# Performance work log

Measured on AMD Instinct MI355X. Metric: run time of the kernel, lower is better.

## Reference

```python
"""Two-layer hybrid decoder trunk with parallel head groups (Hymba-style) and adaLN conditioning.

Each layer is one mixer sub-layer with sandwich RMSNorm and adaLN shift/scale/gate from c:
  h   = RMSNorm_pre(x) * (1 + scale(c)) + shift(c)
  u   = h @ W_in                    (one combined projection, columns split among all head groups)
  y   = concat[FoX(8 heads), RWKV-7(4 heads), MultiPool(4 groups)] * SiLU(gate cols)
  x   = x + gate(c) * RMSNorm_post(y @ W_out)
All mixers are causal (position t reads positions <= t).

Inputs:  x (BATCH, SEQ, D_MODEL) float32, c (BATCH, D_MODEL) float32, per-layer weights stacked on a
         leading DEPTH axis.
Output:  (BATCH, SEQ, D_MODEL)
"""
import jax, jax.numpy as jnp
from jax import lax
import numpy as np

D_MODEL = 1024
BATCH = 8
SEQ = 4096
DEPTH = 2

HEAD_DIM = 64
FOX_HEADS = 8
FOX_W = FOX_HEADS * HEAD_DIM
RWKV_HEADS = 4
RWKV_W = RWKV_HEADS * HEAD_DIM
POOL_GROUPS = 4
POOL_GROUP_DIM = 64
POOL_W = POOL_GROUPS * POOL_GROUP_DIM
POOL_WINDOWS = (2, 4, 8, 16)
D_MIX = FOX_W + RWKV_W + POOL_W
RWKV_DECAY_RANK = 64
RWKV_ICL_RANK = 64
RWKV_SHIFT_W = 3 * RWKV_W + RWKV_DECAY_RANK + RWKV_ICL_RANK
Q_BLOCK = 128
NORM_EPS = 1e-6
RWKV_GN_EPS = 64e-5
DECAY_SCALE = float(np.exp(-0.5))
IN_SPLITS = (FOX_W, FOX_W, FOX_W, FOX_HEADS, RWKV_SHIFT_W, POOL_W, D_MIX)
D_IN = int(sum(IN_SPLITS))
IN_IDX = [int(i) for i in np.cumsum(IN_SPLITS)[:-1]]
RWKV_IDX = [int(i) for i in np.cumsum((RWKV_W, RWKV_W, RWKV_W, RWKV_DECAY_RANK))]


def rms_norm(z, g):
    zf = z.astype(jnp.float32)
    y = zf * lax.rsqrt(jnp.mean(zf * zf, axis=-1, keepdims=True) + NORM_EPS)
    return (y * g.astype(jnp.float32)).astype(z.dtype)


def token_shift(z):
    return jnp.pad(z, ((0, 0), (1, 0), (0, 0)))[:, :-1]


def fox_attention(q, k, v, f_logit, q_gain, k_gain, f_bias):
    """Forgetting attention: softmax(q k^T / sqrt(d) + cum[t] - cum[s]) over s <= t, 128-query blocks."""
    B, S, _ = q.shape

    def heads(z):
        return z.reshape(B, S, FOX_HEADS, HEAD_DIM).transpose(0, 2, 1, 3)

    qh = rms_norm(heads(q), q_gain).astype(jnp.float32) * (HEAD_DIM ** -0.5)
    kh = rms_norm(heads(k), k_gain).astype(jnp.float32)
    vh = heads(v).astype(jnp.float32)
    log_f = jax.nn.log_sigmoid((f_logit + f_bias).astype(jnp.float32))
    cum = jnp.cumsum(log_f, axis=1).transpose(0, 2, 1)
    outs = []
    for i in range(S // Q_BLOCK):
        q0 = i * Q_BLOCK
        L = q0 + Q_BLOCK
        s = jnp.einsum('bhqd,bhkd->bhqk', qh[:, :, q0:L], kh[:, :, :L])
        s = s + cum[:, :, q0:L, None] - cum[:, :, None, :L]
        causal = jnp.arange(L)[None, :] <= (q0 + jnp.arange(Q_BLOCK))[:, None]
        p = jax.nn.softmax(jnp.where(causal, s, -jnp.inf), axis=-1)
        outs.append(jnp.einsum('bhqk,bhkd->bhqd', p, vh[:, :, :L]))
    o = jnp.concatenate(outs, axis=2)
    return o.transpose(0, 2, 1, 3).reshape(B, S, FOX_W).astype(q.dtype)


def rwkv7_time_mix(z, mu, w0, w2, a0, a2, k_k, k_a, r_k, ln_g, ln_b):
    """RWKV-7 time mixing on the projected columns z (B,S,RWKV_SHIFT_W).
    State S (per head, N_v x N_k): S_t = S_{t-1} (diag(w_t) - kk^T (a*kk)) + v_t^T k_t ; o_t = S_t r_t."""
    B, S, _ = z.shape
    zf = z.astype(jnp.float32)
    zf = zf + (token_shift(zf) - zf) * mu.astype(jnp.float32)
    r, k, v, wd, ad = jnp.split(zf, RWKV_IDX, axis=-1)
    log_w = -DECAY_SCALE * jax.nn.sigmoid(w0 + jnp.tanh(wd) @ w2)
    a = jax.nn.sigmoid(a0 + ad @ a2)
    kk = (k * k_k).reshape(B, S, RWKV_HEADS, HEAD_DIM)
    kk = kk / jnp.maximum(jnp.linalg.norm(kk, axis=-1, keepdims=True), 1e-12)
    k = k * (1.0 + (a - 1.0) * k_a)

    def hd(t):
        return t.reshape(B, S, RWKV_HEADS, HEAD_DIM)

    rh, kh, vh, ah = hd(r), hd(k), hd(v), hd(a)
    wh = jnp.exp(hd(log_w))
    xs = tuple(t.transpose(1, 0, 2, 3) for t in (rh, wh, kh, vh, kk, ah))

    def step(state, inp):
        r_t, w_t, k_t, v_t, kk_t, a_t = inp
        sa = jnp.einsum('bhij,bhj->bhi', state, -kk_t)
        state = (state * w_t[:, :, None, :]
                 + sa[..., :, None] * (kk_t * a_t)[:, :, None, :]
                 + v_t[..., :, None] * k_t[:, :, None, :])
        return state, jnp.einsum('bhij,bhj->bhi', state, r_t)

    state0 = jnp.zeros((B, RWKV_HEADS, HEAD_DIM, HEAD_DIM), jnp.float32)
    _, o = lax.scan(step, state0, xs)
    o = o.transpose(1, 0, 2, 3)
    mean = jnp.mean(o, axis=-1, keepdims=True)
    var = jnp.mean(jnp.square(o - mean), axis=-1, keepdims=True)
    o = ((o - mean) * lax.rsqrt(var + RWKV_GN_EPS)).reshape(B, S, RWKV_W) * ln_g + ln_b
    bonus = jnp.sum(rh * kh * r_k, axis=-1, keepdims=True) * vh
    return (o + bonus.reshape(B, S, RWKV_W)).astype(z.dtype)


def trailing_mean(z, w):
    """Mean of z over positions max(0, t-w+1)..t via cumulative sums; z (B,S,C)."""
    S = z.shape[1]
    cs = jnp.pad(jnp.cumsum(z, axis=1), ((0, 0), (1, 0), (0, 0)))
    upper = cs[:, 1:]
    lower = jnp.pad(cs, ((0, 0), (w - 1, 0), (0, 0)))[:, :S]
    count = jnp.minimum(jnp.arange(S) + 1, w).astype(jnp.float32)
    return (upper - lower) / count[None, :, None]


def multiscale_pool(p, pool_w, pool_scale):
    """PoolFormer-style causal pooling: group g uses window POOL_WINDOWS[g]; (mean - token), per-group linear, per-channel scale."""
    B, S, _ = p.shape
    pf = p.astype(jnp.float32).reshape(B, S, POOL_GROUPS, POOL_GROUP_DIM)
    pooled = jnp.stack([trailing_mean(pf[:, :, g], w) - pf[:, :, g]
                        for g, w in enumerate(POOL_WINDOWS)], axis=2)
    y = jnp.einsum('bsgc,gcd->bsgd', pooled, pool_w.astype(jnp.float32))
    return (y.reshape(B, S, POOL_W) * pool_scale).astype(p.dtype)


def setup_inputs(seed: int = 0) -> dict:
    key = jax.random.key(seed)
    ks = jax.random.split(key, 24)
    nrm = lambda k, shape: jax.random.normal(k, shape, jnp.float32)
    L, D = DEPTH, D_MODEL
    return {
        "x": nrm(ks[0], (BATCH, SEQ, D)),
        "c": nrm(ks[1], (BATCH, D)),
        "ada_w": nrm(ks[2], (L, D, 3 * D)) * D ** -0.5,
        "ada_b": nrm(ks[3], (L, 3 * D)) * 0.02,
        "norm_pre": 1.0 + 0.05 * nrm(ks[4], (L, D)),
        "norm_post": 1.0 + 0.05 * nrm(ks[5], (L, D)),
        "w_in": nrm(ks[6], (L, D, D_IN)) * D ** -0.5,
        "fox_q_gain": 1.0 + 0.05 * nrm(ks[7], (L, HEAD_DIM)),
        "fox_k_gain": 1.0 + 0.05 * nrm(ks[8], (L, HEAD_DIM)),
        "fox_f_bias": 2.0 + 0.5 * nrm(ks[9], (L, FOX_HEADS)),
        "rwkv_mu": jax.random.uniform(ks[10], (L, RWKV_SHIFT_W), jnp.float32),
        "rwkv_w0": 0.5 * nrm(ks[11], (L, RWKV_W)),
        "rwkv_w2": nrm(ks[12], (L, RWKV_DECAY_RANK, RWKV_W)) * 0.1,
        "rwkv_a0": 0.1 * nrm(ks[13], (L, RWKV_W)),
        "rwkv_a2": nrm(ks[14], (L, RWKV_ICL_RANK, RWKV_W)) * 0.1,
        "rwkv_k_k": 0.85 + 0.05 * nrm(ks[15], (L, RWKV_W)),
        "rwkv_k_a": 1.0 + 0.05 * nrm(ks[16], (L, RWKV_W)),
        "rwkv_r_k": 0.1 * nrm(ks[17], (L, RWKV_HEADS, HEAD_DIM)),
        "rwkv_ln_g": 1.0 + 0.05 * nrm(ks[18], (L, RWKV_W)),
        "rwkv_ln_b": 0.02 * nrm(ks[19], (L, RWKV_W)),
        "pool_w": nrm(ks[20], (L, POOL_GROUPS, POOL_GROUP_DIM, POOL_GROUP_DIM)) * POOL_GROUP_DIM ** -0.5,
        "pool_scale": 1.0 + 0.1 * nrm(ks[21], (L, POOL_W)),
        "w_out": nrm(ks[22], (L, D_MIX, D)) * D_MIX ** -0.5,
    }


def reference(x, c, ada_w, ada_b, norm_pre, norm_post, w_in, fox_q_gain, fox_k_gain, fox_f_bias,
              rwkv_mu, rwkv_w0, rwkv_w2, rwkv_a0, rwkv_a2, rwkv_k_k, rwkv_k_a, rwkv_r_k,
              rwkv_ln_g, rwkv_ln_b, pool_w, pool_scale, w_out):
    for l in range(DEPTH):
        mod = jax.nn.silu(c) @ ada_w[l] + ada_b[l]
        shift, scale, gate = jnp.split(mod[:, None, :], 3, axis=-1)
        h = rms_norm(x, norm_pre[l]) * (1.0 + scale) + shift
        u = h @ w_in[l]
        q, k, v, f_logit, z_rwkv, p_pool, g = jnp.split(u, IN_IDX, axis=-1)
        y_fox = fox_attention(q, k, v, f_logit, fox_q_gain[l], fox_k_gain[l], fox_f_bias[l])
        y_rwkv = rwkv7_time_mix(z_rwkv, rwkv_mu[l], rwkv_w0[l], rwkv_w2[l], rwkv_a0[l], rwkv_a2[l],
                                rwkv_k_k[l], rwkv_k_a[l], rwkv_r_k[l], rwkv_ln_g[l], rwkv_ln_b[l])
        y_pool = multiscale_pool(p_pool, pool_w[l], pool_scale[l])
        y = jnp.concatenate([y_fox, y_rwkv, y_pool], axis=-1) * jax.nn.silu(g)
        x = x + gate * rms_norm(y @ w_out[l], norm_post[l])
    return x
```

## Files before the change

kernel.hip:

```cpp
#include <hip/hip_runtime.h>
#include <hip/hip_bf16.h>
#include <cstdio>
#include <cstdint>

constexpr int NB = 8, SEQ = 4096, DM = 1024, MTOK = NB * SEQ, NL = 2;
constexpr int D_IN = 3720, NU = 3840;
constexpr int UQ = 0, UK = 512, UV = 1024, UR = 1536  , UP = 2432  , UG = 2688  , UF = 3712  ;
constexpr int SQ = 0, SF = 1536, SR = 1544, SP = 2440, SG = 2696;
constexpr float C2 = 0.125f * 1.4426950408889634f;
constexpr float LOG2E = 1.4426950408889634f;
constexpr float DECAY_SCALE = 0.6065306597126334f;

typedef unsigned short bf16_t;
typedef short bf16x8 __attribute__((ext_vector_type(8)));
typedef float f32x4 __attribute__((ext_vector_type(4)));
typedef unsigned u32x4 __attribute__((ext_vector_type(4)));
typedef unsigned u32x2 __attribute__((ext_vector_type(2)));

__device__ __forceinline__ unsigned f2bf(float f) { unsigned u = __builtin_bit_cast(unsigned, f); return (u + 0x7fffu + ((u >> 16) & 1u)) >> 16; }
__device__ __forceinline__ unsigned pk2(float lo, float hi) { return f2bf(lo) | (f2bf(hi) << 16); }
__device__ __forceinline__ float bf2f(unsigned short b) { return __builtin_bit_cast(float, (unsigned)b << 16); }
__device__ __forceinline__ float bflo(unsigned w) { return __builtin_bit_cast(float, w << 16); }
__device__ __forceinline__ float bfhi(unsigned w) { return __builtin_bit_cast(float, w & 0xffff0000u); }
__device__ __forceinline__ float sigmoidf_(float x) { return 1.f / (1.f + __expf(-x)); }
__device__ __forceinline__ float siluf_(float x) { return x / (1.f + __expf(-x)); }
__device__ __forceinline__ float wave_sum(float v) {
#pragma unroll
    for (int o = 1; o < 64; o <<= 1) v += __shfl_xor(v, o);
    return v;
}

__device__ __forceinline__ int otid() { int t = threadIdx.x; asm volatile("" : "+v"(t)); return t; }

constexpr size_t MiB = 1u << 20;
constexpr size_t WS_CTL = 0;
constexpr size_t WS_MOD = 1 * MiB;
constexpr size_t WS_WT = 2 * MiB;
constexpr size_t WS_WOT = 18 * MiB;
constexpr size_t WS_CB = 22 * MiB;
constexpr size_t WS_XN = 24 * MiB;
constexpr size_t WS_O32 = 24 * MiB;
constexpr size_t WS_BON = 23 * MiB;
constexpr size_t WS_PA = 56 * MiB;
constexpr size_t WS_Y = 88 * MiB;
constexpr size_t WS_U = 152 * MiB;
constexpr size_t WS_Z = 152 * MiB;
constexpr size_t WS_CHK = 392 * MiB;
constexpr int CHK_B = 24576;
constexpr int NCHK = SEQ / 32;
constexpr size_t WS_END = 488 * MiB;
constexpr size_t CTL_ZERO_BYTES = 65536;
constexpr int CW_ATTQ = 8192;
constexpr int CW_BAR = 1024;

struct Params {
    const float *x, *c, *ada_w, *ada_b, *norm_pre, *norm_post, *w_in, *q_gain, *k_gain, *f_bias, *mu, *w0, *w2, *a0, *a2, *k_k, *k_a, *r_k, *ln_g, *ln_b,
        *pool_w, *pool_scale, *w_out;
    float* out;
    unsigned char* ws;
};


#define LAS __attribute__((address_space(3)))
constexpr int NTHREADS = 512;
constexpr int LDS_BYTES = 147456;
constexpr int MISC_OFF = LDS_BYTES - 128;

#define XB_TMO      128
#define XB_XCNT(j)  (256  + 64 * (j))
#define XB_XSUB(j)  (1280 + 64 * (j))
#define XB_XGEN(j)  (2304 + 64 * (j))
#define XB_TOP      3328
#define XB_TOPGEN   3392
#define XCD_BAR_WORDS 3456
#define XB_SPIN_CAP (1u << 18)
__device__ __forceinline__ unsigned xb_ld(unsigned* p)              { return __hip_atomic_load(p, __ATOMIC_RELAXED, __HIP_MEMORY_SCOPE_AGENT); }
__device__ __forceinline__ unsigned xb_add(unsigned* p, unsigned v) { return __hip_atomic_fetch_add(p, v, __ATOMIC_RELAXED, __HIP_MEMORY_SCOPE_AGENT); }
__device__ __forceinline__ unsigned xb_xcc_id() { return (unsigned)__builtin_amdgcn_s_getreg((3 << 11) | 20) & 0xFu; }
#define XB_SPIN(cond, bar) do { unsigned _sp = 0; while (cond) { __builtin_amdgcn_s_sleep(1); \
    if ((++_sp & 255u) == 0u) { if (xb_ld(&(bar)[XB_TMO])) break; if (_sp > XB_SPIN_CAP) { atomicAdd(&(bar)[XB_TMO], 1u); break; } } } } while (0)
struct XcdBarrier { unsigned* bar; unsigned x; volatile LAS unsigned* st; };
__device__ __forceinline__ XcdBarrier xcd_barrier_post(unsigned* bar, volatile LAS unsigned* st) {
    XcdBarrier b; b.bar = bar; b.x = xb_xcc_id(); b.st = st;
    if (threadIdx.x == 0) (void)xb_add(&bar[XB_XCNT(b.x)], 1u);
    return b;
}
__device__ __forceinline__ void xcd_barrier_complete(unsigned* bar, unsigned x, unsigned& nloc, unsigned& nx) {
    const unsigned G = gridDim.x * gridDim.y * gridDim.z;
    unsigned sum, cnt, mine, sp = 0u;
    for (;;) {
        sum = 0u; cnt = 0u; mine = 0u;
// ... 288 lines not shown
__device__ __forceinline__ float max2f(float a,float b){float r;asm("v_max_f32_e32 %0, %1, %2":"=v"(r):"v"(a),"v"(b));return r;}
__device__ __forceinline__ float fadd_s(float a,float b){float r;asm("v_add_f32_e32 %0, %1, %2":"=v"(r):"v"(a),"v"(b));return r;}
__device__ __forceinline__ float fsub_s(float a,float b){float r;asm("v_sub_f32_e32 %0, %1, %2":"=v"(r):"v"(a),"v"(b));return r;}
typedef float f32x4v __attribute__((ext_vector_type(4))); typedef float f32x2_t __attribute__((ext_vector_type(2))); typedef __bf16 bf16x2_t __attribute__((ext_vector_type(2)));
__device__ __forceinline__ unsigned cvtpk_s(float lo,float hi){f32x2_t v={lo,hi};bf16x2_t b=__builtin_convertvector(v,bf16x2_t);return __builtin_bit_cast(unsigned,b);}
#define WAIT_BAR(N) asm volatile("s_waitcnt vmcnt(" #N ") lgkmcnt(0)\n\ts_barrier":::"memory")

__device__ __forceinline__ void qkt(f32x16&p0,f32x16&p1,const char*Kslot,const bf16x8*qr,int r32,int hi){
  const char*kb=Kslot+hi*1024+r32*16;
  #pragma unroll
  for(int d0=0;d0<4;++d0){
    const bf16x8 b0=*reinterpret_cast<const bf16x8*>(kb+d0*2048);
    const bf16x8 b1=*reinterpret_cast<const bf16x8*>(kb+d0*2048+512);
    p0=__builtin_amdgcn_mfma_f32_32x32x16_bf16(b0,qr[d0],p0,0,0,0);p1=__builtin_amdgcn_mfma_f32_32x32x16_bf16(b1,qr[d0],p1,0,0,0);}
}
typedef __attribute__((address_space(3))) const char* lds_cptr;
typedef short v4i16_t __attribute__((ext_vector_type(4)));
__device__ __forceinline__ void kload8(bf16x8*kf,lds_cptr kp){
  kf[0]=*(const __attribute__((address_space(3))) bf16x8*)(kp);      kf[1]=*(const __attribute__((address_space(3))) bf16x8*)(kp+512);
  kf[2]=*(const __attribute__((address_space(3))) bf16x8*)(kp+2048); kf[3]=*(const __attribute__((address_space(3))) bf16x8*)(kp+2560);
  kf[4]=*(const __attribute__((address_space(3))) bf16x8*)(kp+4096); kf[5]=*(const __attribute__((address_space(3))) bf16x8*)(kp+4608);
  kf[6]=*(const __attribute__((address_space(3))) bf16x8*)(kp+6144); kf[7]=*(const __attribute__((address_space(3))) bf16x8*)(kp+6656);
}
__device__ __forceinline__ void kload2(bf16x8*kf,lds_cptr kp,int j){ kf[2*j]=*(const __attribute__((address_space(3))) bf16x8*)(kp+j*2048); kf[2*j+1]=*(const __attribute__((address_space(3))) bf16x8*)(kp+j*2048+512); }
__device__ __forceinline__ s16x4 vtr(lds_cptr p){ return __builtin_bit_cast(s16x4,__builtin_amdgcn_ds_read_tr16_b64_v4i16((__attribute__((address_space(3))) v4i16_t*)p)); }
__device__ __forceinline__ float rowmax(const f32x16&p0,const f32x16&p1){
  float a=max3f(p0[0],p0[1],p1[0]),b=max3f(p0[2],p0[3],p1[1]);a=max3f(a,p1[2],p1[3]);
  #pragma unroll
  for(int r=4;r<16;r+=4){a=max3f(a,p0[r],p0[r+1]);b=max3f(b,p0[r+2],p0[r+3]);a=max3f(a,p1[r],p1[r+1]);b=max3f(b,p1[r+2],p1[r+3]);}
  const float m=max2f(a,b);
  auto rr=__builtin_amdgcn_permlane32_swap(__float_as_uint(m),__float_as_uint(m),false,false);
  return max2f(__uint_as_float(rr[0]),__uint_as_float(rr[1]));
}
__device__ __forceinline__ void pv(f32x16*o,int vb,bf16x8 pa0,bf16x8 pa1,bf16x8 pa2,bf16x8 pa3){
  #pragma unroll
  for(int d0=0;d0<2;++d0){s16x4 lo[4],hi[4];
    #pragma unroll
    for(int ks=0;ks<4;++ks){
      asm volatile("ds_read_b64_tr_b16 %0,%1 offset:%c2":"=&v"(lo[ks]):"v"(vb),"i"(d0*4096+ks*1024):"memory");
      asm volatile("ds_read_b64_tr_b16 %0,%1 offset:%c2":"=&v"(hi[ks]):"v"(vb),"i"(d0*4096+ks*1024+512):"memory");}
    asm volatile("s_waitcnt lgkmcnt(0)":::"memory");SBAR();
    #define PK(k) (bf16x8){lo[k][0],lo[k][1],lo[k][2],lo[k][3],hi[k][0],hi[k][1],hi[k][2],hi[k][3]}
    o[d0]=__builtin_amdgcn_mfma_f32_32x32x16_bf16(pa0,PK(0),o[d0],0,0,0);
    o[d0]=__builtin_amdgcn_mfma_f32_32x32x16_bf16(pa1,PK(1),o[d0],0,0,0);
    o[d0]=__builtin_amdgcn_mfma_f32_32x32x16_bf16(pa2,PK(2),o[d0],0,0,0);
    o[d0]=__builtin_amdgcn_mfma_f32_32x32x16_bf16(pa3,PK(3),o[d0],0,0,0);
    #undef PK
  }
}

#ifndef ATTN_STORE16
#define ATTN_STORE16(p,v) (*(u32x4*)(p)=(v))
#endif
template<int THRL> __device__ __forceinline__ void attn_unit(int b,int h,int qb,const bf16*Q,const bf16*__restrict__ K,const bf16*__restrict__ V,const bf16*Gt,const float*CBg,bf16*O,char*shm){
  int tid_=threadIdx.x; asm volatile("":"+v"(tid_)); const int tid=tid_,lane=tid&63,r32=lane&31,hi=lane>>5; const int wid=__builtin_amdgcn_readfirstlane(tid>>6);
  const long rowbase=(long)b*SEQ; const int q0=qb*QB;
  const bf16*Qw=Q+(rowbase+q0+wid*QBLK)*DM+h*D;
  const bf16*Kh=K+rowbase*DM+h*D,*Vh=V+rowbase*DM+h*D;
  const unsigned lds0=(unsigned)(uintptr_t)shm;
  float*wsf=(float*)(shm+LDS_WS)+wid*64;
  const bf16*ksrc=Kh+(long)lane*DM+wid*8;
  const bf16*vsrc=Vh+(long)(16*(wid&3)+(lane>>2))*DM+(wid>>2)*32+(lane&3)*8;
  const unsigned kdst=lds0+LDS_K+wid*1024, vdst=lds0+LDS_V+wid*1024;
  #define DMA_K(t,slot) glds16(ksrc+(long)(t)*KVBLK*DM,(unsigned)__builtin_amdgcn_readfirstlane(kdst+(slot)))
  #define DMA_V(t,slot) glds16(vsrc+(long)(t)*KVBLK*DM,(unsigned)__builtin_amdgcn_readfirstlane(vdst+(slot)))
  const int vb0=(int)(lds0+LDS_V)+((lane>>4)&1)*32+(lane&3)*8+(4*hi+((lane&15)>>2))*64;
  const char*Kbase=shm+LDS_K; bf16x8 kf[8];
  const lds_cptr shm3=(lds_cptr)shm; const lds_cptr kp0=shm3+LDS_K+hi*1024+r32*16; const lds_cptr vp0=shm3+LDS_V+((lane>>4)&1)*32+(lane&3)*8+(4*hi+((lane&15)>>2))*64;
  const int NT=(q0+QB)/KVBLK;
  { const float*cbsrc=CBg+((long)b*NHEAD+h)*SEQ; float*cbl=(float*)(shm+LDS_CB);
    #pragma unroll
    for(int i=0;i<2;++i){ const int e=(i*512+tid)*4; if(e<q0+QB){ const f32x4v v=*reinterpret_cast<const f32x4v*>(cbsrc+e); *reinterpret_cast<f32x4v*>(cbl+e)=v; } } }
  DMA_K(0,0);DMA_V(0,0);DMA_K(1,SLOTB);
  bf16x8 qr[4];
  #pragma unroll
  for(int d0=0;d0<4;++d0)qr[d0]=*reinterpret_cast<const bf16x8*>(&Qw[(long)r32*DM+d0*16+hi*8]);
  float mhat=0.f,l_reg=0.f;f32x16 o[2];o[0]=f32x16{};o[1]=f32x16{};
  const int qrel=wid*QBLK+r32;
  #define CMASK(P0,P1,t) do{int jb_=(t)-(NT-4); if(jb_>=0)cmask(P0,P1,jb_,qrel,hi);}while(0)
  bool resc=false; f32x16 pA0,pA1,pB0,pB1;
  #define START(P0,P1) do{ const float rm=rowmax(P0,P1); resc=false; \
    { const float dl=__builtin_fmaxf(rm,-16.f); mhat=fadd_s(mhat,dl); mh2=cbq+mhat; \
      _Pragma("unroll") for(int r=0;r<16;++r){P0[r]=fsub_s(P0[r],dl);P1[r]=fsub_s(P1[r],dl);} } \
    _Pragma("unroll") for(int r=0;r<16;++r)P0[r]=__builtin_amdgcn_exp2f(P0[r]); }while(0)
  #define RESC() do{ if(resc){ asm volatile("s_waitcnt lgkmcnt(0)":::"memory"); \
      _Pragma("unroll") for(int d_=0;d_<2;++d_) _Pragma("unroll") for(int r=0;r<16;++r)o[d_][r]*=wsf[crow(r,hi)]; } }while(0)
  int sl_prev=0,sl_cur=0,sl_next=SLOTB;
  #define ROT() do{sl_prev=sl_cur;sl_cur=sl_next;sl_next=(sl_next==(NSLOT-1)*SLOTB)?0:sl_next+SLOTB;}while(0)
  DMA_K(2,2*SLOTB);
  WAIT_BAR(3);
  const lds_cptr cbp=(lds_cptr)shm+LDS_CB+hi*16;
  const float cbq=*(const __attribute__((address_space(3))) float*)((lds_cptr)shm+LDS_CB+4*(q0+wid*QBLK+r32));
  float mh2=cbq;
  #define CBINIT(P0,P1,t) do{ _Pragma("unroll") for(int g_=0;g_<4;++g_){ \
      const f32x4v c0_=*(const __attribute__((address_space(3))) f32x4v*)(cbp+(t)*256+g_*32), c1_=*(const __attribute__((address_space(3))) f32x4v*)(cbp+(t)*256+g_*32+128); \
      _Pragma("unroll") for(int i_=0;i_<4;++i_){P0[4*g_+i_]=c0_[i_]-mh2;P1[4*g_+i_]=c1_[i_]-mh2;} } }while(0)
  CBINIT(pA0,pA1,0);
  qkt(pA0,pA1,Kbase,qr,r32,hi);asm volatile("s_nop 15\n\ts_nop 7":"+v"(pA0),"+v"(pA1));CMASK(pA0,pA1,0);
  START(pA0,pA1);
  _Pragma("unroll") for(int r=0;r<16;++r)pA1[r]=__builtin_amdgcn_exp2f(pA1[r]);
  CBINIT(pB0,pB1,1);
  WAIT_BAR(0);
  DMA_K(3,0);DMA_V(1,SLOTB);
  ROT();
  kload8(kf,kp0+sl_cur);
  WAIT_BAR(2);
  s16x4 vlo[8],vhi[8]; u32x4 pw0,pw1,pw2,pw3;
  #define PKW(P,B) cvtpk_s(P[B],P[B+1])
  #define PAF(k) __builtin_bit_cast(bf16x8,pw##k)
  #define VFR(i) (bf16x8){vlo[i][0],vlo[i][1],vlo[i][2],vlo[i][3],vhi[i][0],vhi[i][1],vhi[i][2],vhi[i][3]}
  #define PIN(x) asm volatile("":"+v"(x))
  #define MX3(a,b,c) __builtin_fmaxf(__builtin_fmaxf((a),(b)),(c))
  #define GAPA(MF,A0,A1,A2,A3,W0,W1,PW) do{ MF; sacc+=A0; sacc+=A1; sacc+=A2; sacc+=A3; PIN(sacc); W0; W1; PIN(PW); SBAR(); }while(0)
  #define EX(v) __builtin_amdgcn_exp2f(v)
  #define GAPB(MF,X,B,PN,CBO) do{ MF; X[B]=EX(X[B]); X[B+1]=EX(X[B+1]); X[B+2]=EX(X[B+2]); X[B+3]=EX(X[B+3]); PIN(X); \
    { const f32x4v c_=*(const __attribute__((address_space(3))) f32x4v*)(cbn_+(CBO)); PN[B]=c_[0]-mh2; PN[B+1]=c_[1]-mh2; PN[B+2]=c_[2]-mh2; PN[B+3]=c_[3]-mh2; PIN(PN); } SBAR(); }while(0)
  #define VRD(i) do{ vlo[i]=vtr(vp_+(((i)>>2)*4096+((i)&3)*1024)); vhi[i]=vtr(vp_+(((i)>>2)*4096+((i)&3)*1024+512)); }while(0)
  #define KRD(G,j) do{ if(G){ kload2(kf,kp0+sl_next,j); SBAR(); } }while(0)
  #define STEP(C0,C1,P0,P1,t,GK,GV,GL) do{ SBAR(); \
    const lds_cptr vp_=vp0+sl_prev; \
    VRD(0); SBAR(); float sacc=(P0[0]+P0[1]); \
    GAPA(C0=__builtin_amdgcn_mfma_f32_32x32x16_bf16(kf[0],qr[0],C0,0,0,0), P0[2],P0[3],P0[4],P0[5],     pw0[0]=PKW(P0,0), pw0[1]=PKW(P0,2), pw0); \
    VRD(4); SBAR(); GAPA(C1=__builtin_amdgcn_mfma_f32_32x32x16_bf16(kf[1],qr[0],C1,0,0,0), P0[6],P0[7],P0[8],P0[9],     pw0[2]=PKW(P0,4), pw0[3]=PKW(P0,6), pw0); \
    VRD(1); SBAR(); GAPA(C0=__builtin_amdgcn_mfma_f32_32x32x16_bf16(kf[2],qr[1],C0,0,0,0),   P0[10],P0[11],P0[12],P0[13], pw1[0]=PKW(P0,8), pw1[1]=PKW(P0,10), pw1); \
    VRD(5); SBAR(); GAPA(C1=__builtin_amdgcn_mfma_f32_32x32x16_bf16(kf[3],qr[1],C1,0,0,0),   P0[14],P0[15],P1[0],P1[1],   pw1[2]=PKW(P0,12),pw1[3]=PKW(P0,14), pw1); \
    VRD(2); SBAR(); GAPA(C0=__builtin_amdgcn_mfma_f32_32x32x16_bf16(kf[4],qr[2],C0,0,0,0),   P1[2],P1[3],P1[4],P1[5],     pw2[0]=PKW(P1,0), pw2[1]=PKW(P1,2), pw2); \
    VRD(6); SBAR(); GAPA(C1=__builtin_amdgcn_mfma_f32_32x32x16_bf16(kf[5],qr[2],C1,0,0,0),   P1[6],P1[7],P1[8],P1[9],     pw2[2]=PKW(P1,4), pw2[3]=PKW(P1,6), pw2); \
    VRD(3); SBAR(); GAPA(C0=__builtin_amdgcn_mfma_f32_32x32x16_bf16(kf[6],qr[3],C0,0,0,0),   P1[10],P1[11],P1[12],P1[13], pw3[0]=PKW(P1,8), pw3[1]=PKW(P1,10), pw3); \
    VRD(7); SBAR(); GAPA(C1=__builtin_amdgcn_mfma_f32_32x32x16_bf16(kf[7],qr[3],C1,0,0,0),   P1[14],P1[15],0.f,0.f,       pw3[2]=PKW(P1,12),pw3[3]=PKW(P1,14), pw3); \
    l_reg+=sacc; \
    if(GK){DMA_K((t)+3,sl_cur);} if(GV){DMA_V((t)+1,sl_next);} \
    CMASK(C0,C1,t); \
    { float a=MX3(C0[0],C0[1],C1[0]),b=MX3(C0[2],C0[3],C1[1]); a=MX3(a,C1[2],C1[3]); \
      _Pragma("unroll") for(int r=4;r<16;r+=4){a=MX3(a,C0[r],C0[r+1]);b=MX3(b,C0[r+2],C0[r+3]);a=MX3(a,C1[r],C1[r+1]);b=MX3(b,C1[r+2],C1[r+3]);} \
      float rm=__builtin_fmaxf(a,b); { auto rr=__builtin_amdgcn_permlane32_swap(__float_as_uint(rm),__float_as_uint(rm),false,false); rm=__builtin_fmaxf(__uint_as_float(rr[0]),__uint_as_float(rr[1])); } \
      resc=false; \
      if(__builtin_expect(__any(rm>(float)THRL),0)){ const float dl=__builtin_fmaxf(rm,0.f); mhat+=dl; \
        _Pragma("unroll") for(int r=0;r<16;++r){C0[r]-=dl;C1[r]-=dl;} \
        mh2=cbq+mhat; \
        const float f=__builtin_amdgcn_exp2f(-dl); l_reg*=f; if(hi==0)wsf[r32]=f; resc=true; } } \
    SBAR(); \
    const lds_cptr cbn_=cbp+((t)+1)*256;                      \
    GAPB(o[0]=__builtin_amdgcn_mfma_f32_32x32x16_bf16(PAF(0),VFR(0),o[0],0,0,0), C0,0, P0,0); \
    GAPB(o[1]=__builtin_amdgcn_mfma_f32_32x32x16_bf16(PAF(0),VFR(4),o[1],0,0,0), C0,4, P0,32); \
// ... 12 lines not shown
    STEP(pA0,pA1,pB0,pB1,t+1,true,true,true);   WAIT_BAR(2); RESC(); ROT();
  }
  #undef CMASK
  #define CMASK(P0,P1,t) do{int jb_=(t)-(NT-4); if(jb_>=0)cmask(P0,P1,jb_,qrel,hi);}while(0)
  #define ENDW(tt) do{ if((tt)+3<NT){WAIT_BAR(2);} else if((tt)+2<NT){WAIT_BAR(1);} else {WAIT_BAR(0);} }while(0)
  for(;t+1<NT;t+=2){
    STEP(pB0,pB1,pA0,pA1,t,(t+3<NT),(t+1<NT),(t+1<NT));       ENDW(t);   RESC(); ROT();
    STEP(pA0,pA1,pB0,pB1,t+1,(t+4<NT),(t+2<NT),(t+2<NT));     ENDW(t+1); RESC(); ROT();
  }
  STEP(pB0,pB1,pA0,pA1,NT-1,false,false,false); RESC();
  { float sacc=pB0[0]+pB0[1]; _Pragma("unroll") for(int r=2;r<16;++r)sacc+=pB0[r]; _Pragma("unroll") for(int r=0;r<16;++r)sacc+=pB1[r]; l_reg+=sacc;
    pw0=(u32x4){PKW(pB0,0),PKW(pB0,2),PKW(pB0,4),PKW(pB0,6)};pw1=(u32x4){PKW(pB0,8),PKW(pB0,10),PKW(pB0,12),PKW(pB0,14)};pw2=(u32x4){PKW(pB1,0),PKW(pB1,2),PKW(pB1,4),PKW(pB1,6)};pw3=(u32x4){PKW(pB1,8),PKW(pB1,10),PKW(pB1,12),PKW(pB1,14)};
    SBAR(); pv(o,vb0+sl_cur,PAF(0),PAF(1),PAF(2),PAF(3)); }
  #undef PKW
  #undef PAF
  #undef VFR
  #undef PIN
  #undef MX3
  #undef GAPA
  #undef GAPB
  #undef EX
  #undef VRD
  #undef KRD
  #undef STEP
  #undef ENDW
  {auto rr=__builtin_amdgcn_permlane32_swap(__float_as_uint(l_reg),__float_as_uint(l_reg),false,false);l_reg=__uint_as_float(rr[0])+__uint_as_float(rr[1]);}
  if(hi==0)wsf[32+r32]=l_reg;asm volatile("s_waitcnt lgkmcnt(0)":::"memory");
  float rli[16];
  #pragma unroll
  for(int r=0;r<16;++r)rli[r]=__builtin_amdgcn_rcpf(wsf[32+crow(r,hi)]);
  bf16*Ow=O+(rowbase+q0+wid*QBLK)*OPITCH+h*D; const bf16*Gw=Gt+(rowbase+q0+wid*QBLK)*DM+h*D;
  { bf16*stg=(bf16*)(shm+LDS_OST)+wid*2048;
    #pragma unroll
    for(int r=0;r<16;++r){const int orow=crow(r,hi);
      #pragma unroll
      for(int d0=0;d0<2;++d0)stg[orow*64+d0*32+r32]=__float2bfloat16(o[d0][r]*rli[r]);}
    asm volatile("s_waitcnt lgkmcnt(0)":::"memory");
    #pragma unroll
    for(int i=0;i<4;++i){const int row=i*8+(lane>>3),ch=lane&7; const u32x4 v=*(const u32x4*)(stg+row*64+ch*8); const u32x4 gq=*(const u32x4*)(Gw+(long)row*DM+ch*8); u32x4 w_;
      #pragma unroll
      for(int k=0;k<4;++k){ const float g0=__builtin_bit_cast(float,gq[k]<<16), g1=__builtin_bit_cast(float,gq[k]&0xffff0000u), x0=__builtin_bit_cast(float,v[k]<<16), x1=__builtin_bit_cast(float,v[k]&0xffff0000u);
        w_[k]=cvtpk_s(x0*g0*__builtin_amdgcn_rcpf(1.f+__builtin_amdgcn_exp2f(-1.4426950408889634f*g0)), x1*g1*__builtin_amdgcn_rcpf(1.f+__builtin_amdgcn_exp2f(-1.4426950408889634f*g1))); }
      ATTN_STORE16(Ow+(long)row*OPITCH+ch*8,w_);} }
  asm volatile("s_waitcnt lgkmcnt(0)\n\ts_barrier":::"memory");
  #undef CBINIT
  #undef DMA_K
  #undef DMA_V
  #undef CMASK
  #undef START
  #undef RESC
  #undef ROT
}
constexpr int ATTN_LDS_BYTES=LDS_BYTES;
struct AttnTensors { const bf16* Q; const bf16* K; const bf16* V; const bf16* G; const float* CB; bf16* O; };
struct AttnUnit { int bh; int qb; };
struct QueueOrder {
  unsigned* ctr; volatile __attribute__((address_space(3))) unsigned* slot;
  __device__ __forceinline__ bool next(int,AttnUnit&u)const{
    if(threadIdx.x==0){ *slot=__hip_atomic_fetch_add(ctr,1u,__ATOMIC_RELAXED,__HIP_MEMORY_SCOPE_AGENT); }
    __syncthreads(); const unsigned t=*slot; __syncthreads();
    if(t>=(unsigned)(BATCH*NHEAD*NQB))return false; u.qb=NQB-1-(int)(t/(BATCH*NHEAD)); u.bh=(int)(t%(BATCH*NHEAD)); return true; }
  __device__ __forceinline__ void a_ready(const AttnUnit&)const{}
  __device__ __forceinline__ void done(const AttnUnit&)const{}
};
template<class Sched,int THRL=8> __device__ __forceinline__ void attn_phase(char*lds,const AttnTensors&T,const Sched&S){
  AttnUnit u;
  for(int i=0;S.next(i,u);++i){ S.a_ready(u); attn_unit<THRL>(u.bh/NHEAD,u.bh%NHEAD,u.qb,T.Q,T.K,T.V,T.G,T.CB,T.O,lds); S.done(u); }
}
#undef SBAR
#undef WAIT_BAR
}

__device__ __forceinline__ int src_col(int n) {
    if (n < 1024) { const int cp = n & 255; return (n & ~255) + 64 * ((cp >> 5) & 3) + 32 * (cp >> 7) + (cp & 31); }
    if (n < 1536) return n;
    if (n < UP) return n - UR + SR;
    if (n < UG) return -1;
    if (n < UF) return n - UG + SG;
    if (n < UF + 8) return n - UF + SF;
    return -2;
}
__device__ __forceinline__ void phase_weights(const Params& p, unsigned char* lds) {
    float (*tile)[65] = (float (*)[65])lds;
    const int tid = otid();
    constexpr int T_IN = (NU / 64) * (DM / 64), T_OUT = (DM / 64) * (DM / 64), PER_L = T_IN + T_OUT;
    for (int it = blockIdx.x; it < NL * PER_L; it += gridDim.x) {
        const int l = it / PER_L; int r = it % PER_L;
        if (r < T_IN) {
            const int nt = r / (DM / 64), kt = r % (DM / 64), n0 = nt * 64, k0 = kt * 64;
            const float* W = p.w_in + (size_t)l * DM * D_IN;
            for (int e = tid; e < 64 * 64; e += NTHREADS) {
                const int kk = e >> 6, nn = e & 63, n = n0 + nn, sc = src_col(n);
                float v = 0.f;
                if (sc >= 0) v = W[(size_t)(k0 + kk) * D_IN + sc];
                else if (sc == -1) {
                    const int g = (n - UP) >> 6, d = (n - UP) & 63;
                    const float* pw = p.pool_w + ((size_t)l * 4 + g) * 64 * 64;
                    const float* wr = W + (size_t)(k0 + kk) * D_IN + SP + g * 64;
                    float s = 0.f;
                    for (int cc = 0; cc < 64; ++cc) s += wr[cc] * pw[cc * 64 + d];
                    v = s;
                }
                tile[kk][nn] = v;
            }
            __syncthreads();
            bf16_t* WT = (bf16_t*)(p.ws + WS_WT) + (size_t)l * NU * DM;
            for (int e = tid; e < 64 * 32; e += NTHREADS) {
                const int nn = e >> 5, kp = (e & 31) * 2;
                *(unsigned*)(WT + (size_t)(n0 + nn) * DM + k0 + kp) = pk2(tile[kp][nn], tile[kp + 1][nn]);
            }
            __syncthreads();
        } else {
            r -= T_IN;
            const int nt = r / (DM / 64), kt = r % (DM / 64), n0 = nt * 64, k0 = kt * 64;
            const float* W = p.w_out + (size_t)l * DM * DM;
            for (int e = tid; e < 64 * 64; e += NTHREADS) { const int kk = e >> 6, nn = e & 63; tile[kk][nn] = W[(size_t)(k0 + kk) * DM + n0 + nn]; }
            __syncthreads();
            bf16_t* WOT = (bf16_t*)(p.ws + WS_WOT) + (size_t)l * DM * DM;
            for (int e = tid; e < 64 * 32; e += NTHREADS) {
                const int nn = e >> 5, kp = (e & 31) * 2;
// ... 138 lines not shown
#pragma unroll
            for (int n = 0; n < 4; ++n)
#pragma unroll
                for (int r = 0; r < 4; ++r)
                    C[(size_t)(m0 + wv * 16 + (lane >> 4) * 4 + r) * N + n0 + n * 16 + (lane & 15)] = (bf16_t)f2bf(acc[n][r] * scale[r] * gain[n]);
        } else {
            float* C = (float*)Cout;
#pragma unroll
            for (int n = 0; n < 4; ++n)
#pragma unroll
                for (int r = 0; r < 4; ++r) C[(size_t)(m0 + wv * 16 + (lane >> 4) * 4 + r) * N + n0 + n * 16 + (lane & 15)] = acc[n][r];
        }
    }
}

__device__ __forceinline__ void phase_cum(const Params& p, int l, unsigned char* lds) {
    float (*wtot)[8] = (float (*)[8])lds;
    const int tid = otid(), lane = tid & 63, wv = tid >> 6;
    const bf16_t* U = (const bf16_t*)(p.ws + WS_U);
    float* CB = (float*)(p.ws + WS_CB);
    for (int b = blockIdx.x; b < NB; b += gridDim.x) {
        float pre[8][8];
        float run[8];
#pragma unroll
        for (int h = 0; h < 8; ++h) run[h] = 0.f;
#pragma unroll
        for (int i = 0; i < 8; ++i) {
            const u32x4 w = *(const u32x4*)(U + (size_t)(b * SEQ + tid * 8 + i) * NU + UF);
            float f[8] = {bflo(w.x), bfhi(w.x), bflo(w.y), bfhi(w.y), bflo(w.z), bfhi(w.z), bflo(w.w), bfhi(w.w)};
#pragma unroll
            for (int h = 0; h < 8; ++h) {
                const float xx = f[h] + p.f_bias[l * 8 + h];
                const float ls = fminf(xx, 0.f) - __logf(1.f + __expf(-fabsf(xx)));
                run[h] += -ls * LOG2E;
                pre[i][h] = run[h];
            }
        }
        float exc[8];
#pragma unroll
        for (int h = 0; h < 8; ++h) {
            float v = run[h];
#pragma unroll
            for (int o = 1; o < 64; o <<= 1) { const float t = __shfl_up(v, o); if (lane >= o) v += t; }
            if (lane == 63) wtot[wv][h] = v;
            exc[h] = v - run[h];
        }
        __syncthreads();
#pragma unroll
        for (int h = 0; h < 8; ++h) { float base = 0.f; for (int w2 = 0; w2 < wv; ++w2) base += wtot[w2][h]; exc[h] += base; }
#pragma unroll
        for (int h = 0; h < 8; ++h)
#pragma unroll
            for (int i = 0; i < 8; ++i) CB[((size_t)b * 8 + h) * SEQ + tid * 8 + i] = exc[h] + pre[i][h];
        __syncthreads();
    }
}

typedef _Float16 h8 __attribute__((ext_vector_type(8)));
typedef _Float16 h4 __attribute__((ext_vector_type(4)));
typedef float f32x2 __attribute__((ext_vector_type(2)));
template <int CTRL> __device__ __forceinline__ float dpp_add(float x) {
    const int y = __builtin_amdgcn_update_dpp(0, __builtin_bit_cast(int, x), CTRL, 0xF, 0xF, true);
    return x + __builtin_bit_cast(float, y);
}
__device__ __forceinline__ float row16_sum(float x) {
    x = dpp_add<0xB1>(x); x = dpp_add<0x4E>(x); x = dpp_add<0x141>(x); x = dpp_add<0x140>(x); return x;
}
__device__ __forceinline__ float wave_sum_fast(float x) {
    x = row16_sum(x);
    { const unsigned xi = __builtin_bit_cast(unsigned, x); auto rr = __builtin_amdgcn_permlane16_swap(xi, xi, false, false); const unsigned r0 = rr[0], r1 = rr[1]; x = __builtin_bit_cast(float, r0) + __builtin_bit_cast(float, r1); }
    { const unsigned xi = __builtin_bit_cast(unsigned, x); auto rr = __builtin_amdgcn_permlane32_swap(xi, xi, false, false); const unsigned r0 = rr[0], r1 = rr[1]; x = __builtin_bit_cast(float, r0) + __builtin_bit_cast(float, r1); }
    return x;
}
__device__ __forceinline__ f32x4 mma_nt16(f32x4 acc, const LAS unsigned char* A, int pa, const LAS unsigned char* Bt, int pb, int K, int lane) {
    const LAS unsigned char* ap = A + (lane & 15) * pa + (lane >> 4) * 16;
    const LAS unsigned char* bp = Bt + (lane & 15) * pb + (lane >> 4) * 16;
#pragma unroll
    for (int k = 0; k < K; k += 32) {
        const bf16x8 a = *(const LAS bf16x8*)(ap + 2 * k), b = *(const LAS bf16x8*)(bp + 2 * k);
        acc = __builtin_amdgcn_mfma_f32_16x16x32_bf16(a, b, acc, 0, 0, 0);
    }
    return acc;
}
constexpr int CK_W2T = 0, CK_A2T = 9216, CK_XW = 18432, CK_XA = 23040, CK_SWF = 27648, CK_SAF = 35968, CK_TOT = 44288, CK_EGL = 46336;
constexpr int CK_KT = 46592, CK_RT = 51200, CK_BH = 55808, CK_KH = 60416, CK_RHS = 65024, CK_VT = 81920, CK_BBT = 87040, CK_KBT = 92160, CK_LF = 97280;
constexpr int CK_AAK = 101888, CK_AQB = 104448, CK_AQK = 107008, CK_W1T = 109568, CK_W2N = 114688, CK_OUT = 119808;
constexpr int P72 = 144, P40 = 80, PSF = 65 * 4, PRHS = 132 * 4, PLF = 36 * 4;
__device__ __forceinline__ float fsigmoid(float x) { return __builtin_amdgcn_rcpf(1.f + __expf(-x)); }
__device__ __forceinline__ float ftanh(float x) { return 1.f - 2.f * __builtin_amdgcn_rcpf(1.f + __expf(2.f * x)); }
typedef float f32x2c __attribute__((ext_vector_type(2))); typedef __bf16 bf16x2c __attribute__((ext_vector_type(2)));
__device__ __forceinline__ unsigned cvtpk(float lo, float hi) { const f32x2c v = {lo, hi}; const bf16x2c b = __builtin_convertvector(v, bf16x2c); return __builtin_bit_cast(unsigned, b); }
__device__ __forceinline__ bf16_t cvt1(float x) { return (bf16_t)(cvtpk(x, x) & 0xffffu); }
__device__ __forceinline__ void phase_rwkv_chunk(const Params& p, int l, unsigned char* lds_) {
    LAS unsigned char* lds = (LAS unsigned char*)lds_;
    const int tid = otid(), lane = tid & 63, wv = __builtin_amdgcn_readfirstlane(tid >> 6);
    const int h = (int)blockIdx.x & 3, c = h * 64 + lane;
    const bf16_t* U = (const bf16_t*)(p.ws + WS_U);
    float* BON = (float*)(p.ws + WS_BON);
    unsigned char* CHK = p.ws + WS_CHK;
    for (int e = tid; e < 2 * 64 * 64; e += NTHREADS) {
        const int which = e >> 12, k = (e >> 6) & 63, cc = e & 63;
        const float v = (which ? p.a2 : p.w2)[((size_t)l * 64 + k) * 256 + h * 64 + cc];
        *(LAS bf16_t*)(lds + (which ? CK_A2T : CK_W2T) + cc * P72 + k * 2) = cvt1(v);
    }
    const float mur = p.mu[l * 896 + c], muk = p.mu[l * 896 + 256 + c], muv = p.mu[l * 896 + 512 + c], muw = p.mu[l * 896 + 768 + lane], mua = p.mu[l * 896 + 832 + lane];
    const float w0c = p.w0[l * 256 + c], a0c = p.a0[l * 256 + c], kkc = p.k_k[l * 256 + c], kac = p.k_a[l * 256 + c], rkc = p.r_k[l * 256 + c];
// ... 265 lines not shown
        s += cur;
        const int cnt = (t + 1 < W) ? t + 1 : W;
        const float yv = (s * __builtin_amdgcn_rcpf((float)cnt) - cur) * scl;
        const float gv = bf2f(gg[i]);
        yp[(size_t)i * DM] = (bf16_t)f2bf(yv * gv * __builtin_amdgcn_rcpf(1.f + __expf(-gv)));
        const int k = i - W + 1;
        s -= (k >= 0) ? bf2f(xc[k >= 0 ? k : 0]) : bf2f(xp[k < 0 ? -k - 1 : 0]);
    }
}
__device__ __forceinline__ void phase_pool(const Params& p, int l) {
    const bf16_t* U = (const bf16_t*)(p.ws + WS_U);
    bf16_t* Y = (bf16_t*)(p.ws + WS_Y);
    const int tid = otid(), c = tid & 255, sub = tid >> 8, g = __builtin_amdgcn_readfirstlane(c >> 6);
    const float scl = p.pool_scale[l * 256 + c];
    for (int it = blockIdx.x * 2 + sub; it < MTOK / 16; it += gridDim.x * 2) {
        const int m0 = it * 16, t0 = m0 % SEQ;
        const bf16_t* up = U + (size_t)m0 * NU + UP + c;
        bf16_t* yp = Y + (size_t)m0 * DM + 768 + c;
        if (g == 0) pool_item<2>(up, yp, t0, scl); else if (g == 1) pool_item<4>(up, yp, t0, scl); else if (g == 2) pool_item<8>(up, yp, t0, scl); else pool_item<16>(up, yp, t0, scl);
    }
}

__global__ void __launch_bounds__(NTHREADS, 2) mega_fwd(Params p) {
    extern __shared__ __attribute__((aligned(16))) unsigned char lds[];
    volatile LAS unsigned* MISC = (volatile LAS unsigned*)((LAS unsigned char*)lds + MISC_OFF);
    if (threadIdx.x < 32) MISC[threadIdx.x] = 0u;
    __syncthreads();
    XcdBarrier bar = xcd_barrier_post((unsigned*)(p.ws + WS_CTL) + CW_BAR, MISC + 8);
#define GRID_BAR() do { XcdBarrier b_ = bar; unsigned* bp_ = (unsigned*)(p.ws + WS_CTL) + CW_BAR; asm volatile("" : "+s"(bp_)); b_.bar = bp_; xcd_barrier(b_); } while (0)
    bf16_t* XN = (bf16_t*)(p.ws + WS_XN); bf16_t* Y = (bf16_t*)(p.ws + WS_Y); bf16_t* U = (bf16_t*)(p.ws + WS_U); bf16_t* Z = (bf16_t*)(p.ws + WS_Z);

    phase_weights(p, lds);
    phase_mod(p, lds);
    GRID_BAR();
    phase_rows(p, 0, 0);
    GRID_BAR();
#pragma unroll 1
    for (int l = 0; l < NL; ++l) {
        const bf16_t* WT = (const bf16_t*)(p.ws + WS_WT) + (size_t)l * NU * DM;
        const bf16_t* WOT = (const bf16_t*)(p.ws + WS_WOT) + (size_t)l * DM * DM;
        {
            pg8::Gemm g{XN, WT, MTOK, NU, DM}; pg8::StaticOrder S; S.init(MTOK, NU, (int)gridDim.x, (int)blockIdx.x);
            pg8::EpiU E{U, p.q_gain + l * 64, p.k_gain + l * 64, NU};
            pg8::gemm_phase<pg8::EpiU, pg8::StaticOrder, true, true>((LAS unsigned char*)lds, g, S, E);
        }
        GRID_BAR();
        phase_cum(p, l, lds);
        phase_rwkv_chunk(p, l, lds);
        phase_pool(p, l);
        GRID_BAR();
        if (blockIdx.x < NB * 4) phase_rwkv_chain(p, lds, (int)blockIdx.x);
        {
            const attn_body::AttnTensors AT{(const attn_body::bf16*)(U + UQ), (const attn_body::bf16*)(U + UK), (const attn_body::bf16*)(U + UV), (const attn_body::bf16*)(U + UG),
                                            (const float*)(p.ws + WS_CB), (attn_body::bf16*)Y};
            const attn_body::QueueOrder S{(unsigned*)(p.ws + WS_CTL) + CW_ATTQ + l * 64, MISC + 16};
            attn_body::attn_phase<attn_body::QueueOrder>((char*)lds, AT, S);
        }
        GRID_BAR();
        phase_rwkv_fin(p, l);
        GRID_BAR();
        {
            pg8::Gemm g{Y, WOT, MTOK, DM, DM}; pg8::StaticOrder S; S.init(MTOK, DM, (int)gridDim.x, (int)blockIdx.x);
            pg8::EpiB16 E{Z, DM};
            pg8::gemm_phase<pg8::EpiB16, pg8::StaticOrder, true, true>((LAS unsigned char*)lds, g, S, E);
        }
        GRID_BAR();
        phase_rows(p, 1, l);
        if (l + 1 < NL) GRID_BAR();
    }
}

extern "C" void kernel_launch(void* const* d_in, const int* in_sizes, int n_in, void* d_out, int out_size, void* d_ws, size_t ws_size, hipStream_t stream) {
    static int grid = 0;
    if (grid == 0) {
        if (n_in != 23 || ws_size < WS_END) { fprintf(stderr, "kernel_launch: unexpected n_in %d / ws_size %zu\n", n_in, ws_size); grid = -1; return; }
        int dev = 0, cus = 0, per_cu = 0;
        if (hipGetDevice(&dev) != hipSuccess || hipDeviceGetAttribute(&cus, hipDeviceAttributeMultiprocessorCount, dev) != hipSuccess) { grid = -1; return; }
        if (hipFuncSetAttribute((const void*)mega_fwd, hipFuncAttributeMaxDynamicSharedMemorySize, LDS_BYTES) != hipSuccess) { fprintf(stderr, "kernel_launch: hipFuncSetAttribute failed\n"); grid = -1; return; }
        if (hipOccupancyMaxActiveBlocksPerMultiprocessor(&per_cu, (const void*)mega_fwd, NTHREADS, LDS_BYTES) != hipSuccess || per_cu < 1) { fprintf(stderr, "kernel_launch: occupancy query failed (%d)\n", per_cu); grid = -1; return; }
        grid = cus;
        if (grid <= NB * 8) { fprintf(stderr, "kernel_launch: grid %d too small\n", grid); grid = -1; return; }
    }
    if (grid < 0) return;
    (void)hipMemsetAsync((char*)d_ws + WS_CTL, 0, CTL_ZERO_BYTES, stream);
    Params p{};
    const float** f = (const float**)&p;
    for (int i = 0; i < 23; ++i) f[i] = (const float*)d_in[i];
    p.out = (float*)d_out; p.ws = (unsigned char*)d_ws;
    void* args[] = {&p};
    hipError_t e = hipLaunchCooperativeKernel((const void*)mega_fwd, dim3(grid), dim3(NTHREADS), args, LDS_BYTES, stream);
    if (e != hipSuccess) fprintf(stderr, "cooperative launch failed: %s (grid %d)\n", hipGetErrorString(e), grid);
}
```

Baseline: 1.823 ms.

## Skip fully-decayed KV blocks in forgetting attention using a per-block decay bound

While computing the cumulative log-forget sums, each query block now gets a starting KV tile index, chosen by bounding the largest possible q·k logit from the q/k gains. Earlier KV tiles whose cumulative decay is below that bound are treated as negligible, and attention starts from the first tile that can still contribute, which reduces the causal KV loop length for strongly forgetting heads. The skip is bounded-error rather than exact. Its effect depends on the data's forget-gate values, and the bound is derived from the gains and assumes normalized q/k.

```diff
diff --git a/kernel.hip b/kernel.hip
--- a/kernel.hip
+++ b/kernel.hip
@@ -37,6 +37,7 @@
 constexpr size_t WS_MOD = 1 * MiB;
 constexpr size_t WS_WT = 2 * MiB;
 constexpr size_t WS_WOT = 18 * MiB;
+constexpr size_t WS_TS = 512 * 1024;
 constexpr size_t WS_CB = 22 * MiB;
 constexpr size_t WS_XN = 24 * MiB;
 constexpr size_t WS_O32 = 24 * MiB;
@@ -431,11 +432,12 @@
 #ifndef ATTN_STORE16
 #define ATTN_STORE16(p,v) (*(u32x4*)(p)=(v))
 #endif
-template<int THRL> __device__ __forceinline__ void attn_unit(int b,int h,int qb,const bf16*Q,const bf16*__restrict__ K,const bf16*__restrict__ V,const bf16*Gt,const float*CBg,bf16*O,char*shm){
+template<int THRL> __device__ __forceinline__ void attn_unit(int b,int h,int qb,const bf16*Q,const bf16*__restrict__ K,const bf16*__restrict__ V,const bf16*Gt,const float*CBg,const int*TSg,bf16*O,char*shm){
   int tid_=threadIdx.x; asm volatile("":"+v"(tid_)); const int tid=tid_,lane=tid&63,r32=lane&31,hi=lane>>5; const int wid=__builtin_amdgcn_readfirstlane(tid>>6);
   const long rowbase=(long)b*SEQ; const int q0=qb*QB;
   const bf16*Qw=Q+(rowbase+q0+wid*QBLK)*DM+h*D;
-  const bf16*Kh=K+rowbase*DM+h*D,*Vh=V+rowbase*DM+h*D;
+  const int ts=__builtin_amdgcn_readfirstlane(TSg[(b*NHEAD+h)*NQB+qb]);
+  const bf16*Kh=K+(rowbase+(long)ts*KVBLK)*DM+h*D,*Vh=V+(rowbase+(long)ts*KVBLK)*DM+h*D;
   const unsigned lds0=(unsigned)(uintptr_t)shm;
   float*wsf=(float*)(shm+LDS_WS)+wid*64;
   const bf16*ksrc=Kh+(long)lane*DM+wid*8;
@@ -446,7 +448,7 @@
   const int vb0=(int)(lds0+LDS_V)+((lane>>4)&1)*32+(lane&3)*8+(4*hi+((lane&15)>>2))*64;
   const char*Kbase=shm+LDS_K; bf16x8 kf[8];
   const lds_cptr shm3=(lds_cptr)shm; const lds_cptr kp0=shm3+LDS_K+hi*1024+r32*16; const lds_cptr vp0=shm3+LDS_V+((lane>>4)&1)*32+(lane&3)*8+(4*hi+((lane&15)>>2))*64;
-  const int NT=(q0+QB)/KVBLK;
+  const int NT=(q0+QB)/KVBLK-ts;
   { const float*cbsrc=CBg+((long)b*NHEAD+h)*SEQ; float*cbl=(float*)(shm+LDS_CB);
     #pragma unroll
     for(int i=0;i<2;++i){ const int e=(i*512+tid)*4; if(e<q0+QB){ const f32x4v v=*reinterpret_cast<const f32x4v*>(cbsrc+e); *reinterpret_cast<f32x4v*>(cbl+e)=v; } } }
@@ -468,7 +470,7 @@
   #define ROT() do{sl_prev=sl_cur;sl_cur=sl_next;sl_next=(sl_next==(NSLOT-1)*SLOTB)?0:sl_next+SLOTB;}while(0)
   DMA_K(2,2*SLOTB);
   WAIT_BAR(3);
-  const lds_cptr cbp=(lds_cptr)shm+LDS_CB+hi*16;
+  const lds_cptr cbp=(lds_cptr)shm+LDS_CB+hi*16+ts*256;
   const float cbq=*(const __attribute__((address_space(3))) float*)((lds_cptr)shm+LDS_CB+4*(q0+wid*QBLK+r32));
   float mh2=cbq;
   #define CBINIT(P0,P1,t) do{ _Pragma("unroll") for(int g_=0;g_<4;++g_){ \
@@ -587,7 +589,7 @@
   #undef ROT
 }
 constexpr int ATTN_LDS_BYTES=LDS_BYTES;
-struct AttnTensors { const bf16* Q; const bf16* K; const bf16* V; const bf16* G; const float* CB; bf16* O; };
+struct AttnTensors { const bf16* Q; const bf16* K; const bf16* V; const bf16* G; const float* CB; const int* TS; bf16* O; };
 struct AttnUnit { int bh; int qb; };
 struct QueueOrder {
   unsigned* ctr; volatile __attribute__((address_space(3))) unsigned* slot;
@@ -600,7 +602,7 @@
 };
 template<class Sched,int THRL=8> __device__ __forceinline__ void attn_phase(char*lds,const AttnTensors&T,const Sched&S){
   AttnUnit u;
-  for(int i=0;S.next(i,u);++i){ S.a_ready(u); attn_unit<THRL>(u.bh/NHEAD,u.bh%NHEAD,u.qb,T.Q,T.K,T.V,T.G,T.CB,T.O,lds); S.done(u); }
+  for(int i=0;S.next(i,u);++i){ S.a_ready(u); attn_unit<THRL>(u.bh/NHEAD,u.bh%NHEAD,u.qb,T.Q,T.K,T.V,T.G,T.CB,T.TS,T.O,lds); S.done(u); }
 }
 #undef SBAR
 #undef WAIT_BAR
@@ -845,6 +847,25 @@
         for (int h = 0; h < 8; ++h)
 #pragma unroll
             for (int i = 0; i < 8; ++i) CB[((size_t)b * 8 + h) * SEQ + tid * 8 + i] = exc[h] + pre[i][h];
+        float* cbe = (float*)(lds + 256);
+        float* cbq0 = cbe + 512;
+#pragma unroll
+        for (int h = 0; h < 8; ++h) { if ((tid & 7) == 7) cbe[h * 64 + (tid >> 3)] = exc[h] + pre[7][h]; if ((tid & 31) == 0) cbq0[h * 16 + (tid >> 5)] = exc[h] + pre[0][h]; }
+        __syncthreads();
+        {
+            float gq = fabsf(p.q_gain[l * 64 + lane]), gk = fabsf(p.k_gain[l * 64 + lane]);
+#pragma unroll
+            for (int o = 1; o < 64; o <<= 1) { gq = fmaxf(gq, __shfl_xor(gq, o)); gk = fmaxf(gk, __shfl_xor(gk, o)); }
+            const float dskip = 2.f * 1.02f * (64.f * C2) * gq * gk + 52.f;
+            int* TS = (int*)(p.ws + WS_TS);
+            for (int it = wv; it < 8 * 16; it += 8) {
+                const int h = it >> 4, qb = it & 15, nt = 4 * qb + 4;
+                const bool pr = (lane < nt) && (cbe[h * 64 + lane] < cbq0[h * 16 + qb] - dskip);
+                int ts = __popcll(__ballot(pr));
+                ts &= ~1; ts = ts < nt - 4 ? ts : nt - 4;
+                if (lane == 0) TS[(b * 8 + h) * 16 + qb] = ts;
+            }
+        }
         __syncthreads();
     }
 }
@@ -1216,7 +1237,7 @@
         if (blockIdx.x < NB * 4) phase_rwkv_chain(p, lds, (int)blockIdx.x);
         {
             const attn_body::AttnTensors AT{(const attn_body::bf16*)(U + UQ), (const attn_body::bf16*)(U + UK), (const attn_body::bf16*)(U + UV), (const attn_body::bf16*)(U + UG),
-                                            (const float*)(p.ws + WS_CB), (attn_body::bf16*)Y};
+                                            (const float*)(p.ws + WS_CB), (const int*)(p.ws + WS_TS), (attn_body::bf16*)Y};
             const attn_body::QueueOrder S{(unsigned*)(p.ws + WS_CTL) + CW_ATTQ + l * 64, MISC + 16};
             attn_body::attn_phase<attn_body::QueueOrder>((char*)lds, AT, S);
         }
```

Result: faster. 1.669 ms (-8.5%).
